# Optimization experiments

Measured on AMD Instinct MI355X. Metric: run time of the kernel, lower is better.

## Reference

```python
"""One layer of a hybrid decoder trunk (Hymba-style parallel head groups).

Per layer:
  h  = RMSNorm(x)
  [diff-attn q/k/v | retention q/k/v/gate] = h @ W_in   (one combined projection)
  A  = differential attention (4 heads, ALiBi, causal) -> per-head RMSNorm * (1 - lambda_init)
  R  = multi-scale retention (4 heads, chunkwise recurrent, causal) -> per-head RMSNorm * swish(gate)
  x  = x + concat(A, R) @ W_o
  x  = x + CrossAttn(RMSNorm(x), RMSNorm(mem))   (4 heads over 256 memory tokens)
  x  = x + SwiGLU(RMSNorm(x))
out = RMSNorm_final(x)

Inputs: x (BATCH, SEQ, D_MODEL), mem (BATCH, 256, D_MODEL), per-layer weights stacked on a
leading DEPTH axis. Output: (BATCH, SEQ, D_MODEL).
"""
import math
import jax, jax.numpy as jnp
from jax import lax
import numpy as np

D_MODEL = 2048
BATCH = 4
SEQ = 2048
DEPTH = 1

MEM_LEN = 256
DA_HEADS = 4
DA_HEAD_DIM = 128
DA_V_DIM = 2 * DA_HEAD_DIM
RET_HEADS = 4
RET_QK_DIM = 128
RET_V_DIM = 256
MIX_WIDTH = DA_HEADS * DA_V_DIM + RET_HEADS * RET_V_DIM
COL_SIZES = (
    DA_HEADS * 2 * DA_HEAD_DIM,
    DA_HEADS * 2 * DA_HEAD_DIM,
    DA_HEADS * DA_V_DIM,
    RET_HEADS * RET_QK_DIM,
    RET_HEADS * RET_QK_DIM,
    RET_HEADS * RET_V_DIM,
    RET_HEADS * RET_V_DIM,
)
IN_COLS = sum(COL_SIZES)
XATTN_HEADS = 4
XATTN_HEAD_DIM = D_MODEL // XATTN_HEADS
D_FF = ((8 * D_MODEL + 3 * 256 - 1) // (3 * 256)) * 256
BLOCK = 128
CHUNK = 128
NORM_EPS = 1e-6
NEG_INF = -1e30


def rmsnorm(x, g=None, eps=NORM_EPS):
    x32 = x.astype(jnp.float32)
    y = x32 * lax.rsqrt(jnp.mean(x32 * x32, axis=-1, keepdims=True) + eps)
    if g is not None:
        y = y * g.astype(jnp.float32)
    return y.astype(x.dtype)


def alibi_slopes(n_heads):
    return jnp.asarray(2.0 ** (-8.0 * np.arange(1, n_heads + 1) / n_heads), dtype=jnp.float32)


def retention_log_gammas(n_heads):
    return jnp.asarray(np.log(1.0 - 2.0 ** (-5.0 - np.arange(n_heads))), dtype=jnp.float32)


def split_cols(p):
    out, start = [], 0
    for size in COL_SIZES:
        out.append(p[..., start:start + size])
        start += size
    return out


def diff_attention(q, k, v, lam, slopes):
    """q, k: (B,S,H,2,d); v: (B,S,H,2d); causal, ALiBi on both maps. -> (B,S,H,2d)"""
    b, s, h, _, d = q.shape
    nb = s // BLOCK
    scale = d ** -0.5
    qb = q.reshape(b, nb, BLOCK, h, 2, d).transpose(1, 0, 2, 3, 4, 5)
    kpos = jnp.arange(s)
    lam32 = lam.astype(jnp.float32)

    def one_block(args):
        qi, i = args
        qpos = i * BLOCK + jnp.arange(BLOCK)
        sc = jnp.einsum('bqhcd,bkhcd->bhcqk', qi, k).astype(jnp.float32) * scale
        dist = (qpos[:, None] - kpos[None, :]).astype(jnp.float32)
        bias = -slopes[:, None, None, None] * dist
        sc = jnp.where(dist >= 0, sc + bias, NEG_INF)
        p = jax.nn.softmax(sc, axis=-1)
        a = p[:, :, 0] - lam32 * p[:, :, 1]
        return jnp.einsum('bhqk,bkhe->bqhe', a.astype(v.dtype), v)

    out = lax.map(one_block, (qb, jnp.arange(nb)))
    return out.transpose(1, 0, 2, 3, 4).reshape(b, s, h, v.shape[-1])


def retention(q, k, v, log_gamma):
    """Chunkwise-recurrent multi-scale retention. q,k: (B,S,H,dk); v: (B,S,H,dv) -> (B,S,H,dv)"""
    b, s, h, dk = q.shape
    dv = v.shape[-1]
    n = s // CHUNK
    f32 = jnp.float32
    qc = q.astype(f32).reshape(b, n, CHUNK, h, dk).transpose(1, 0, 2, 3, 4)
    kc = (k.astype(f32) * dk ** -0.5).reshape(b, n, CHUNK, h, dk).transpose(1, 0, 2, 3, 4)
    vc = v.astype(f32).reshape(b, n, CHUNK, h, dv).transpose(1, 0, 2, 3, 4)
    idx = jnp.arange(CHUNK, dtype=f32)
    diff = idx[:, None] - idx[None, :]
    intra = jnp.where(diff >= 0, jnp.exp(log_gamma[:, None, None] * jnp.maximum(diff, 0.0)), 0.0)
    q_decay = jnp.exp(log_gamma[None, :] * (idx[:, None] + 1.0))[None, :, :, None]
    k_decay = jnp.exp(log_gamma[None, :] * (CHUNK - 1.0 - idx[:, None]))[None, :, :, None]
    chunk_decay = jnp.exp(log_gamma * CHUNK)[None, :, None, None]

    def step(state, inp):
        qi, ki, vi = inp
        scores = jnp.einsum('bihd,bjhd->bhij', qi, ki) * intra
        inner = jnp.einsum('bhij,bjhe->bihe', scores, vi)
        cross = jnp.einsum('bihd,bhde->bihe', qi, state) * q_decay
        new_state = state * chunk_decay + jnp.einsum('bjhd,bjhe->bhde', ki * k_decay, vi)
        return new_state, inner + cross

    state0 = jnp.zeros((b, h, dk, dv), f32)
    _, out = lax.scan(step, state0, (qc, kc, vc))
    return out.transpose(1, 0, 2, 3, 4).reshape(b, s, h, dv).astype(q.dtype)


def setup_inputs(seed: int = 0) -> dict:
    key = jax.random.key(seed)
    ks = jax.random.split(key, 24)
    f32 = jnp.float32

    def w(k, shape, fan_in):
        return jax.random.normal(k, shape, f32) * fan_in ** -0.5

    def gain(k, shape):
        return 1.0 + 0.02 * jax.random.normal(k, shape, f32)

    return {
        "x": jax.random.normal(ks[0], (BATCH, SEQ, D_MODEL), f32),
        "mem": jax.random.normal(ks[1], (BATCH, MEM_LEN, D_MODEL), f32),
        "norm_mix_g": gain(ks[2], (DEPTH, D_MODEL)),
        "w_in": w(ks[3], (DEPTH, D_MODEL, IN_COLS), D_MODEL),
        "lambda_q1": 0.1 * jax.random.normal(ks[4], (DEPTH, DA_HEAD_DIM), f32),
        "lambda_k1": 0.1 * jax.random.normal(ks[5], (DEPTH, DA_HEAD_DIM), f32),
        "lambda_q2": 0.1 * jax.random.normal(ks[6], (DEPTH, DA_HEAD_DIM), f32),
        "lambda_k2": 0.1 * jax.random.normal(ks[7], (DEPTH, DA_HEAD_DIM), f32),
        "da_subln_g": gain(ks[8], (DEPTH, DA_V_DIM)),
        "w_o": w(ks[9], (DEPTH, MIX_WIDTH, D_MODEL), MIX_WIDTH),
        "norm_x_g": gain(ks[10], (DEPTH, D_MODEL)),
        "norm_mem_g": gain(ks[11], (DEPTH, D_MODEL)),
        "w_xq": w(ks[12], (DEPTH, D_MODEL, D_MODEL), D_MODEL),
        "w_xk": w(ks[13], (DEPTH, D_MODEL, D_MODEL), D_MODEL),
        "w_xv": w(ks[14], (DEPTH, D_MODEL, D_MODEL), D_MODEL),
        "w_xo": w(ks[15], (DEPTH, D_MODEL, D_MODEL), D_MODEL),
        "norm_ffn_g": gain(ks[16], (DEPTH, D_MODEL)),
        "w_gate": w(ks[17], (DEPTH, D_MODEL, D_FF), D_MODEL),
        "w_up": w(ks[18], (DEPTH, D_MODEL, D_FF), D_MODEL),
        "w_down": w(ks[19], (DEPTH, D_FF, D_MODEL), D_FF),
        "norm_f_g": gain(ks[20], (D_MODEL,)),
    }


def reference(x, mem, norm_mix_g, w_in, lambda_q1, lambda_k1, lambda_q2, lambda_k2,
              da_subln_g, w_o, norm_x_g, norm_mem_g, w_xq, w_xk, w_xv, w_xo,
              norm_ffn_g, w_gate, w_up, w_down, norm_f_g):
    b, s, _ = x.shape
    slopes = alibi_slopes(DA_HEADS)
    log_gamma = retention_log_gammas(RET_HEADS)
    for l in range(DEPTH):
        lam_init = 0.8 - 0.6 * math.exp(-0.3 * l)
        h = rmsnorm(x, norm_mix_g[l])
        proj = h @ w_in[l]
        dq, dk, dv, rq, rk, rv, rg = split_cols(proj)
        lam = (jnp.exp(jnp.sum(lambda_q1[l] * lambda_k1[l]))
               - jnp.exp(jnp.sum(lambda_q2[l] * lambda_k2[l])) + lam_init)
        da = diff_attention(dq.reshape(b, s, DA_HEADS, 2, DA_HEAD_DIM),
                            dk.reshape(b, s, DA_HEADS, 2, DA_HEAD_DIM),
                            dv.reshape(b, s, DA_HEADS, DA_V_DIM), lam, slopes)
        da = rmsnorm(da, da_subln_g[l]) * (1.0 - lam_init)
        ret = retention(rq.reshape(b, s, RET_HEADS, RET_QK_DIM),
                        rk.reshape(b, s, RET_HEADS, RET_QK_DIM),
                        rv.reshape(b, s, RET_HEADS, RET_V_DIM), log_gamma)
        ret = rmsnorm(ret).reshape(b, s, RET_HEADS * RET_V_DIM) * jax.nn.silu(rg)
        mixed = jnp.concatenate([da.reshape(b, s, DA_HEADS * DA_V_DIM), ret], axis=-1)
        x = x + mixed @ w_o[l]
        hx = rmsnorm(x, norm_x_g[l])
        hm = rmsnorm(mem, norm_mem_g[l])
        xq = (hx @ w_xq[l]).reshape(b, s, XATTN_HEADS, XATTN_HEAD_DIM)
        xk = (hm @ w_xk[l]).reshape(b, MEM_LEN, XATTN_HEADS, XATTN_HEAD_DIM)
        xv = (hm @ w_xv[l]).reshape(b, MEM_LEN, XATTN_HEADS, XATTN_HEAD_DIM)
        sc = jnp.einsum('bqhd,bkhd->bhqk', xq, xk).astype(jnp.float32) * XATTN_HEAD_DIM ** -0.5
        p = jax.nn.softmax(sc, axis=-1).astype(x.dtype)
        xo = jnp.einsum('bhqk,bkhd->bqhd', p, xv).reshape(b, s, D_MODEL)
        x = x + xo @ w_xo[l]
        hf = rmsnorm(x, norm_ffn_g[l])
        x = x + (jax.nn.silu(hf @ w_gate[l]) * (hf @ w_up[l])) @ w_down[l]
    return rmsnorm(x, norm_f_g)
```

## Files before the change

### kernel.hip

```cpp
#include <hip/hip_runtime.h>
#include <cstdio>
#include <cstdint>
namespace pg8 {
#define PG8_LAS __attribute__((address_space(3)))
typedef unsigned short bf16_t;
typedef short bf16x8 __attribute__((ext_vector_type(8)));
typedef float f32x4 __attribute__((ext_vector_type(4)));
typedef unsigned u32x4 __attribute__((ext_vector_type(4)));
constexpr int BM = 256, BK = 64, HALF = 128, HTB = HALF * BK * 2  , STAGE_BYTES = 8 * HTB, NXCD = 8, WGM = 8;

__host__ __device__ __forceinline__ int lds_byte(int r, int c) { const int st = (r >> 4) * 2 + (c >> 5), rr = r & 15, cc = c & 31, ob = rr * 64 + cc * 2; return st * 1024 + (ob ^ (((ob >> 9) & 1) << 5)); }
__host__ __device__ __forceinline__ void stage_rc(int b, int& R, int& C) { const int st = b / 1024, sb = b % 1024, swz = sb ^ (((sb >> 9) & 1) << 5); R = (st >> 1) * 16 + swz / 64; C = (st & 1) * 32 + (swz % 64) / 2; }
__host__ __device__ __forceinline__ int perm32(int rho) { const int n = rho >> 4, i = rho & 15; return 8 * (i >> 2) + 4 * n + (i & 3); }

struct Unit { int pm, pn; };
struct Gemm { const bf16_t* A; const bf16_t* Bt; int M, N, K; };

struct StaticOrder {
    int nM, nN, nwg, G, c;
    __host__ __device__ void init(int M, int N, int G_, int c_) { nM = M / BM; nN = N / BM; nwg = nM * nN; G = G_; c = c_; }
    __host__ __device__ bool next(int i, Unit& u) const {
        const long L = (long)i * G + c; if (L >= nwg) return false;
        int wgid = (int)L; { const int q = nwg / NXCD, r = nwg % NXCD, xcd = wgid % NXCD, off = wgid / NXCD; wgid = (xcd < r ? xcd * (q + 1) : r * (q + 1) + (xcd - r) * q) + off; }
        const int nig = WGM * nN, gid = wgid / nig, fm = gid * WGM, gsz = (nM - fm) < WGM ? (nM - fm) : WGM;
        u.pm = fm + ((wgid % nig) % gsz); u.pn = (wgid % nig) / gsz; return true;
    }
    __device__ __forceinline__ void a_ready(const Unit&) const {}
    __device__ __forceinline__ void done(const Unit&) const {}
};

__device__ __forceinline__ unsigned cvt_pk_bf16(float lo, float hi) { unsigned r; asm volatile("v_cvt_pk_bf16_f32 %0, %1, %2" : "=v"(r) : "v"(lo), "v"(hi)); return r; }
typedef float f32x2 __attribute__((ext_vector_type(2)));
struct OneUnit { int pm, pn;
    __device__ __forceinline__ bool next(int i, Unit& u) const { if (i != 0) return false; u.pm = pm; u.pn = pn; return true; }
    __device__ __forceinline__ void a_ready(const Unit&) const {}
    __device__ __forceinline__ void done(const Unit&) const {}
};
typedef unsigned u32x2 __attribute__((ext_vector_type(2)));
struct EpiBf16 {
    static constexpr bool PERM = true, AFTER_DRAIN = false;
    bf16_t* O; int ldc;
    __device__ __forceinline__ void operator()(const f32x4 (&acc)[2][2][4][2], const Unit& u, int wr, int wc, int fr, int fq) const {
        const int row0 = u.pm * BM + wr * 64 + fr, col0 = u.pn * BM + wc * 32 + 8 * fq;
#pragma unroll
        for (int ai = 0; ai < 2; ++ai)
#pragma unroll
            for (int m = 0; m < 4; ++m) { bf16_t* rowp = O + (size_t)(row0 + ai * HALF + m * 16) * ldc + col0;
#pragma unroll
                for (int bj = 0; bj < 2; ++bj) { const f32x4 v0 = acc[ai][bj][m][0], v1 = acc[ai][bj][m][1];
                    u32x4 w; w.x = cvt_pk_bf16(v0[0], v0[1]); w.y = cvt_pk_bf16(v0[2], v0[3]); w.z = cvt_pk_bf16(v1[0], v1[1]); w.w = cvt_pk_bf16(v1[2], v1[3]);
                    *(u32x4*)(rowp + bj * HALF) = w; } }
    }
};
struct EpiScaleBf16 {
    static constexpr bool PERM = true, AFTER_DRAIN = false;
    bf16_t* O; int ldc; const float* ssq;
    __device__ __forceinline__ void operator()(const f32x4 (&acc)[2][2][4][2], const Unit& u, int wr, int wc, int fr, int fq) const {
        const int row0 = u.pm * BM + wr * 64 + fr, col0 = u.pn * BM + wc * 32 + 8 * fq;
#pragma unroll
        for (int ai = 0; ai < 2; ++ai)
#pragma unroll
            for (int m = 0; m < 4; ++m) { const int row = row0 + ai * HALF + m * 16; bf16_t* rowp = O + (size_t)row * ldc + col0;
                const float r = 1.0f / sqrtf(ssq[row] * (1.0f / 2048.0f) + 1e-6f);
#pragma unroll
                for (int bj = 0; bj < 2; ++bj) { const f32x4 v0 = acc[ai][bj][m][0] * r, v1 = acc[ai][bj][m][1] * r;
                    u32x4 w; w.x = cvt_pk_bf16(v0[0], v0[1]); w.y = cvt_pk_bf16(v0[2], v0[3]); w.z = cvt_pk_bf16(v1[0], v1[1]); w.w = cvt_pk_bf16(v1[2], v1[3]);
                    *(u32x4*)(rowp + bj * HALF) = w; } }
    }
};
__device__ __forceinline__ float silu_f(float g) { return g * __builtin_amdgcn_rcpf(1.0f + __builtin_amdgcn_exp2f(-1.4426950408889634f * g)); }
struct EpiSwiGLU {
    static constexpr bool PERM = true, AFTER_DRAIN = false;
    bf16_t* O; int ldc; const float* ssq;
    __device__ __forceinline__ void operator()(const f32x4 (&acc)[2][2][4][2], const Unit& u, int wr, int wc, int fr, int fq) const {
        const int row0 = u.pm * BM + wr * 64 + fr, col0 = u.pn * HALF + wc * 32 + 8 * fq;
#pragma unroll
        for (int ai = 0; ai < 2; ++ai)
#pragma unroll
            for (int m = 0; m < 4; ++m) { const int row = row0 + ai * HALF + m * 16; bf16_t* rowp = O + (size_t)row * ldc + col0;
                const float r = 1.0f / sqrtf(ssq[row] * (1.0f / 2048.0f) + 1e-6f);
                float h[8];
#pragma unroll
                for (int n = 0; n < 2; ++n)
#pragma unroll
                    for (int j = 0; j < 4; ++j) { const float g = acc[ai][0][m][n][j] * r, up = acc[ai][1][m][n][j] * r; h[n * 4 + j] = silu_f(g) * up; }
                u32x4 w; w.x = cvt_pk_bf16(h[0], h[1]); w.y = cvt_pk_bf16(h[2], h[3]); w.z = cvt_pk_bf16(h[4], h[5]); w.w = cvt_pk_bf16(h[6], h[7]);
                *(u32x4*)rowp = w; }
    }
};
struct EpiRes {
    static constexpr bool PERM = false, AFTER_DRAIN = false;
    const float* base; float* out; bf16_t* xb; float* ssq; int ldc;
    __device__ __forceinline__ void operator()(const f32x4 (&acc)[2][2][4][2], const Unit& u, int wr, int wc, int fr, int fq) const {
        const int row0 = u.pm * BM + wr * 64 + fr, col0 = u.pn * BM + wc * 32 + 4 * fq;
#pragma unroll
        for (int ai = 0; ai < 2; ++ai)
#pragma unroll
            for (int m = 0; m < 4; ++m) { const int row = row0 + ai * HALF + m * 16; const size_t off = (size_t)row * ldc + col0; float s = 0.f;
#pragma unroll
                for (int bj = 0; bj < 2; ++bj)
#pragma unroll
                    for (int n = 0; n < 2; ++n) { const size_t o2 = off + bj * HALF + n * 16; const f32x4 v = *(const f32x4*)(base + o2) + acc[ai][bj][m][n];
                        *(f32x4*)(out + o2) = v; s += (v[0] * v[0] + v[1] * v[1]) + (v[2] * v[2] + v[3] * v[3]);
                        if (xb) { u32x2 w; w.x = cvt_pk_bf16(v[0], v[1]); w.y = cvt_pk_bf16(v[2], v[3]); *(u32x2*)(xb + o2) = w; } }
                s += __int_as_float(__builtin_amdgcn_ds_swizzle(__float_as_int(s), (16 << 10) | 0x1f)); { auto rr = __builtin_amdgcn_permlane32_swap(__float_as_uint(s), __float_as_uint(s), false, false); s = __uint_as_float(rr[0]) + __uint_as_float(rr[1]); }
                if (fq == 0) atomicAdd(ssq + row, s);
                if (m & 1) asm volatile("" ::: "memory"); }
    }
};
template <class Epi, class Sched, bool ALIGN_EPI = false, bool SP2 = false>
__device__ __forceinline__ void gemm_phase(PG8_LAS unsigned char* lds, const Gemm g, const Sched& S, const Epi& E, const int wave_id) {
    int lane_; asm volatile("v_mbcnt_lo_u32_b32 %0, -1, 0\n\tv_mbcnt_hi_u32_b32 %0, -1, %0" : "=v"(lane_)); const int tid_ = wave_id * 64 + lane_;
    const int tid = tid_, wid = wave_id, lane = tid & 63, wr = wid >> 2, wc = wid & 3, fr = lane & 15, fq = lane >> 4;
    const int K = g.K, nt = K / BK;
    unsigned voffA[2], voffB[2];
#pragma unroll
    for (int i = 0; i < 2; ++i) { int R, C; stage_rc(tid * 16 + i * 8192, R, C); const int Rb = Epi::PERM ? ((R & ~31) + perm32(R & 31)) : R;
        voffA[i] = (unsigned)(R * K + C) * 2u; voffB[i] = (unsigned)(Rb * K + C) * 2u; }
    const size_t kstep = (size_t)(BK * 2);
    const size_t hstep = (size_t)HALF * K * 2;
    const size_t tstep = 2 * hstep;
    const unsigned ldsw = (unsigned)wid * 1024u;
    const int aoff = lds_byte(wr * 64 + fr, fq * 8), boff = lds_byte(wc * 32 + fr, fq * 8);
#define PG8_SA(b, h) (((b) * 2 + (h)) * HTB)
#define PG8_SB(b, h) ((4 + (b) * 2 + (h)) * HTB)
#define PG8_STAGE(bufoff, gbase, voff) do { _Pragma("unroll") for (int _i = 0; _i < 2; ++_i) \
        __builtin_amdgcn_global_load_lds((const unsigned*)((const char*)(gbase) + (voff)[_i]), (PG8_LAS unsigned*)(lds + (bufoff) + ldsw + _i * 8192), 16, 0, 0); } while (0)
#define PG8_LDA(dst, b, h) do { _Pragma("unroll") for (int m = 0; m < 4; ++m) _Pragma("unroll") for (int k = 0; k < 2; ++k) dst[m][k] = *(const PG8_LAS bf16x8*)(lds + PG8_SA(b, h) + aoff + m * 2048 + k * 1024); } while (0)
#define PG8_LDB(dst, b, h) do { _Pragma("unroll") for (int n = 0; n < 2; ++n) _Pragma("unroll") for (int k = 0; k < 2; ++k) dst[n][k] = *(const PG8_LAS bf16x8*)(lds + PG8_SB(b, h) + boff + n * 2048 + k * 1024); } while (0)
#define PG8_MMA(ai, bj, At, Bt) do { __builtin_amdgcn_s_setprio(1); _Pragma("unroll") for (int m = 0; m < 4; ++m) _Pragma("unroll") for (int n = 0; n < 2; ++n) _Pragma("unroll") for (int k = 0; k < 2; ++k) \
        acc[ai][bj][m][n] = __builtin_amdgcn_mfma_f32_16x16x32_bf16(Bt[n][k], At[m][k], acc[ai][bj][m][n], 0, 0, 0); __builtin_amdgcn_s_setprio(0); } while (0)
#define PG8_WAIT_V(n) asm volatile("s_waitcnt vmcnt(" #n ")" ::: "memory")
#define PG8_WAIT_L(n) asm volatile("s_waitcnt lgkmcnt(" #n ")" ::: "memory")
#define PG8_BAR __builtin_amdgcn_s_barrier()
#define PG8_SCHED __builtin_amdgcn_sched_barrier(0)
    Unit cur, nxt; int ui = 0;
    if (!S.next(0, cur)) return;
    f32x4 acc[2][2][4][2];
#pragma unroll
    for (int a = 0; a < 2; ++a)
#pragma unroll
        for (int b = 0; b < 2; ++b)
#pragma unroll
            for (int m = 0; m < 4; ++m)
#pragma unroll
                for (int n = 0; n < 2; ++n) acc[a][b][m][n] = (f32x4){0.f, 0.f, 0.f, 0.f};
    bf16x8 At[4][2], B0[2][2], B1[2][2];
    const char* cA = (const char*)g.A + (size_t)cur.pm * tstep; const char* cB = (const char*)g.Bt + (size_t)cur.pn * tstep;
    S.a_ready(cur);
    if constexpr (SP2) {
        PG8_STAGE(PG8_SB(0, 0), cB, voffB); PG8_STAGE(PG8_SB(0, 1), cB + hstep, voffB); PG8_STAGE(PG8_SA(0, 0), cA, voffA); PG8_STAGE(PG8_SA(0, 1), cA + hstep, voffA);
        if (wr == 1) PG8_BAR;
        PG8_WAIT_V(2); PG8_BAR;
        PG8_STAGE(PG8_SB(1, 0), cB + kstep, voffB); PG8_STAGE(PG8_SA(1, 0), cA + kstep, voffA); PG8_STAGE(PG8_SB(1, 1), cB + hstep + kstep, voffB);
        PG8_WAIT_V(6); PG8_BAR;
    } else {
        PG8_STAGE(PG8_SB(0, 0), cB, voffB); PG8_STAGE(PG8_SA(0, 0), cA, voffA); PG8_STAGE(PG8_SB(0, 1), cB + hstep, voffB); PG8_STAGE(PG8_SA(0, 1), cA + hstep, voffA);
        if (wr == 1) PG8_BAR;
        PG8_WAIT_V(4); PG8_BAR;
        PG8_STAGE(PG8_SB(1, 0), cB + kstep, voffB); PG8_STAGE(PG8_SA(1, 0), cA + kstep, voffA); PG8_STAGE(PG8_SB(1, 1), cB + hstep + kstep, voffB);
        PG8_WAIT_V(6); PG8_BAR;
    }
    for (;;) {
        const bool has_next = S.next(ui + 1, nxt);
        const char* nA = has_next ? (const char*)g.A + (size_t)nxt.pm * tstep : cA; const char* nB = has_next ? (const char*)g.Bt + (size_t)nxt.pn * tstep : cB;
        for (int t = 0; t < nt; t += 2) {
            const bool last = (t == nt - 2);
            const char* a1 = cA + (size_t)(t + 1) * kstep;
            const char* a2 = last ? nA : cA + (size_t)(t + 2) * kstep; const char* b2 = last ? nB : cB + (size_t)(t + 2) * kstep;
            const char* a3 = a2 + kstep; const char* b3 = b2 + kstep;
            if (last && has_next) S.a_ready(nxt);
            if constexpr (SP2) {
            PG8_LDB(B0, 0, 0); PG8_LDB(B1, 0, 1); PG8_SCHED; PG8_LDA(At, 0, 0); PG8_STAGE(PG8_SA(1, 1), a1 + hstep, voffA);
            PG8_WAIT_V(8); PG8_WAIT_L(0); PG8_BAR; PG8_MMA(0, 0, At, B0); PG8_MMA(0, 1, At, B1); PG8_BAR; PG8_SCHED;
            PG8_LDA(At, 0, 1); PG8_STAGE(PG8_SB(0, 0), b2, voffB); PG8_STAGE(PG8_SB(0, 1), b2 + hstep, voffB); PG8_STAGE(PG8_SA(0, 0), a2, voffA);
            PG8_WAIT_V(8); PG8_WAIT_L(0); PG8_BAR; PG8_MMA(1, 0, At, B0); PG8_MMA(1, 1, At, B1); PG8_BAR; PG8_SCHED;
            PG8_LDB(B0, 1, 0); PG8_LDB(B1, 1, 1); PG8_SCHED; PG8_LDA(At, 1, 0); PG8_STAGE(PG8_SA(0, 1), a2 + hstep, voffA);
            PG8_WAIT_V(8); PG8_WAIT_L(0); PG8_BAR; PG8_MMA(0, 0, At, B0); PG8_MMA(0, 1, At, B1); PG8_BAR; PG8_SCHED;
            PG8_LDA(At, 1, 1); PG8_STAGE(PG8_SB(1, 0), b3, voffB); PG8_STAGE(PG8_SB(1, 1), b3 + hstep, voffB); PG8_STAGE(PG8_SA(1, 0), a3, voffA);
            PG8_WAIT_V(8); PG8_WAIT_L(0); PG8_BAR; PG8_MMA(1, 0, At, B0); PG8_MMA(1, 1, At, B1); PG8_BAR; PG8_SCHED;
            } else {
            PG8_LDB(B0, 0, 0); PG8_SCHED; PG8_LDA(At, 0, 0); PG8_STAGE(PG8_SA(1, 1), a1 + hstep, voffA);
            PG8_WAIT_L(8); PG8_BAR; PG8_WAIT_L(0); PG8_MMA(0, 0, At, B0); PG8_BAR; PG8_SCHED;
            PG8_LDB(B1, 0, 1); PG8_STAGE(PG8_SB(0, 0), b2, voffB);
            PG8_BAR; PG8_WAIT_L(0); PG8_MMA(0, 1, At, B1); PG8_BAR;
            PG8_LDA(At, 0, 1); PG8_STAGE(PG8_SA(0, 0), a2, voffA);
            PG8_BAR; PG8_WAIT_L(0); PG8_MMA(1, 0, At, B0); PG8_BAR; PG8_SCHED;
            PG8_STAGE(PG8_SB(0, 1), b2 + hstep, voffB);
            PG8_WAIT_V(6); PG8_BAR; PG8_MMA(1, 1, At, B1); PG8_BAR;
            PG8_LDB(B0, 1, 0); PG8_SCHED; PG8_LDA(At, 1, 0); PG8_STAGE(PG8_SA(0, 1), a2 + hstep, voffA);
            PG8_WAIT_L(8); PG8_BAR; PG8_WAIT_L(0); PG8_MMA(0, 0, At, B0); PG8_BAR; PG8_SCHED;
            PG8_LDB(B1, 1, 1); PG8_STAGE(PG8_SB(1, 0), b3, voffB);
            PG8_BAR; PG8_WAIT_L(0); PG8_MMA(0, 1, At, B1); PG8_BAR;
            PG8_LDA(At, 1, 1); PG8_STAGE(PG8_SA(1, 0), a3, voffA);
            PG8_BAR; PG8_WAIT_L(0); PG8_MMA(1, 0, At, B0); PG8_BAR; PG8_SCHED;
            PG8_STAGE(PG8_SB(1, 1), b3 + hstep, voffB);
            PG8_WAIT_V(6); PG8_BAR; PG8_MMA(1, 1, At, B1); PG8_BAR;
            }
        }
        if constexpr (ALIGN_EPI) { if (wr == 0) PG8_BAR; }
        if constexpr (!Epi::AFTER_DRAIN) { int l2_; asm volatile("v_mbcnt_lo_u32_b32 %0, -1, 0\n\tv_mbcnt_hi_u32_b32 %0, -1, %0" : "=v"(l2_)); E(acc, cur, wr, wc, l2_ & 15, l2_ >> 4); S.done(cur); }
        if (!has_next) break;
#pragma unroll
        for (int a = 0; a < 2; ++a)
#pragma unroll
            for (int b = 0; b < 2; ++b)
#pragma unroll
                for (int m = 0; m < 4; ++m)
#pragma unroll
                    for (int n = 0; n < 2; ++n) acc[a][b][m][n] = (f32x4){0.f, 0.f, 0.f, 0.f};
        cur = nxt; cA = nA; cB = nB; ++ui;
        if constexpr (ALIGN_EPI) { if (wr == 1) PG8_BAR; }
    }
    PG8_WAIT_V(0);
    if constexpr (!ALIGN_EPI) { if (wr == 0) PG8_BAR; }
    PG8_BAR;
    if constexpr (Epi::AFTER_DRAIN) { E.fused(acc, cur, wr, wc, fr, fq, lds, wid, lane); S.done(cur); }
#undef PG8_SA
#undef PG8_SB
#undef PG8_STAGE
#undef PG8_LDA
#undef PG8_LDB
#undef PG8_MMA
#undef PG8_WAIT_V
#undef PG8_WAIT_L
#undef PG8_BAR
#undef PG8_SCHED
}
}

constexpr int NWAVES = 8;
constexpr int BATCH = 4, SEQ = 2048, DM = 2048, MTOK = BATCH * SEQ, MEMLEN = 256, MMEM = BATCH * MEMLEN, INC = 6144, DFF = 5632;
constexpr float NORM_EPS = 1e-6f;
constexpr size_t MiB = 1u << 20;
constexpr size_t WS_CTL = 0, CTL_ZERO_BYTES = 64 * 1024;
constexpr size_t WS_SSQ = 1 * MiB;
constexpr size_t WS_WIN = 2 * MiB, WS_WO = 26 * MiB, WS_WXQ = 34 * MiB, WS_WXKV = 42 * MiB, WS_WXO = 58 * MiB, WS_WGU = 66 * MiB, WS_WD = 110 * MiB;
constexpr size_t WS_HM = 132 * MiB, WS_XKV = 136 * MiB;
constexpr size_t WS_B = 144 * MiB;
constexpr size_t WS_C = 176 * MiB;
constexpr size_t WS_A = 208 * MiB;
constexpr size_t WS_END = 304 * MiB;
constexpr int CW_BAR = 4096, CW_Q = 8192;
constexpr int RING_OFF = 0, RING_BYTES = 131072;
constexpr int NAIVE_WAVE_BYTES = 17408;
constexpr int LDSCTL_OFF = 143360, MISC_OFF = LDSCTL_OFF + 320;
constexpr int LDS_BYTES = 147456;
static_assert(NWAVES * NAIVE_WAVE_BYTES <= LDSCTL_OFF && MISC_OFF + 128 <= LDS_BYTES, "LDS map");

#define GAS __attribute__((address_space(1)))
#define LAS __attribute__((address_space(3)))
typedef unsigned short bf16;
typedef unsigned v4u __attribute__((ext_vector_type(4)));
typedef unsigned v2u __attribute__((ext_vector_type(2)));
typedef float f32x4 __attribute__((ext_vector_type(4)));
typedef GAS unsigned gu32;
#define RLX_AGENT __ATOMIC_RELAXED, __HIP_MEMORY_SCOPE_AGENT
// ... 309 lines not shown
#pragma unroll
        for (int r = 0; r < 16; ++r)
#pragma unroll
            for (int d0 = 0; d0 < 4; ++d0) Ow[(size_t)crow(r, hi) * DM + d0 * 32] = (bf16)f2bf(o[d0][r]);
        asm volatile("s_waitcnt vmcnt(0)" ::: "memory"); __syncthreads();
    }
}

template <int MODE> __device__ __forceinline__ void causal_stage(LAS unsigned char* buf, const bf16* PROJ, int b, int h, int j, int wid, unsigned vk0, unsigned vk1, unsigned vv) {
    const char* base = (const char*)(PROJ + (size_t)(b * SEQ + 64 * j) * INC);
#pragma unroll
    for (int t = 0; t < 2; ++t) { const int n = 2 * wid + t; const size_t ro = (size_t)(8 * wid + 4 * t) * (INC * 2); const unsigned vk = t ? vk1 : vk0;
        if (MODE == 0) { glds16(base + ro + (1024 + h * 256) * 2 + vk, buf + n * 1024); glds16(base + ro + (1024 + h * 256 + 128) * 2 + vk, buf + 16384 + n * 1024); }
        else glds16(base + ro + (3584 + h * 128) * 2 + vk, buf + n * 1024); }
#pragma unroll
    for (int t = 0; t < 4; ++t) { const int n = 4 * wid + t;
        glds16(base + (size_t)((wid >> 1) * 16 + (wid & 1) * 4) * (INC * 2) + ((MODE == 0 ? 2048 : 4096) + h * 256 + 64 * t) * 2 + vv, buf + (MODE == 0 ? 32768 : 16384) + n * 1024); }
}
template <int MODE> __device__ __forceinline__ void causal_unit(LAS unsigned char* L, const bf16* PROJ, bf16* MIX, const float* subg, float lam, int b, int h, int i, const int wid) {
    constexpr int TILE_BYTES = MODE == 0 ? 65536 : 49152, V_OFF = MODE == 0 ? 32768 : 16384;
    constexpr float NEG = -1.0e30f, LOG2E = 1.4426950408889634f, C = 0.08838834764831845f * LOG2E;
    const int lane = lane_id_fresh();
    const int r32 = lane & 31, hi = lane >> 5;
    const int w4 = MODE == 0 ? (wid & 3) : wid, comp = MODE == 0 ? (wid >> 2) : 0;
    const int R0 = (MODE == 0 ? 128 : 256) * i + 32 * w4, NT = (MODE == 0 ? 2 : 4) * (i + 1), qpos = R0 + r32;
    const bf16* Qw = PROJ + (size_t)(b * SEQ + qpos) * INC + (MODE == 0 ? h * 256 + comp * 128 : 3072 + h * 128) + hi * 8;
    bf16x8 qr[8];
#pragma unroll
    for (int d0 = 0; d0 < 8; ++d0) qr[d0] = *(const bf16x8*)(Qw + d0 * 16);
    const float slope2 = __uint_as_float(__builtin_amdgcn_readfirstlane(__float_as_uint(MODE == 0 ? __builtin_amdgcn_exp2f(-2.0f * (float)(h + 1)) * LOG2E : -__builtin_amdgcn_logf(1.0f - __builtin_amdgcn_exp2f(-5.0f - (float)h)))));
    float m = NEG, l = 0.f; f32x16 o[8];
#pragma unroll
    for (int d0 = 0; d0 < 8; ++d0) o[d0] = f32x16{};
    LAS float* al = (LAS float*)(L + 131072 + 256 * wid); LAS float* li = al + 32;
    const int vb = v_rd_base(lane);
    unsigned vk0, vk1, vv; stage_voffs(lane, (unsigned)(INC * 2), vk0, vk1, vv);
    causal_stage<MODE>(L, PROJ, b, h, 0, wid, vk0, vk1, vv);
    asm volatile("s_waitcnt vmcnt(0)" ::: "memory"); __syncthreads();
#pragma unroll 1
    for (int j = 0; j < NT; ++j) {
        LAS unsigned char* cur = L + (j & 1) * TILE_BYTES; LAS unsigned char* nxt = L + ((j + 1) & 1) * TILE_BYTES;
        if (j + 1 < NT) causal_stage<MODE>(nxt, PROJ, b, h, j + 1, wid, vk0, vk1, vv);
        const LAS unsigned char* Kt = cur + comp * 16384; const LAS unsigned char* Vt = cur + V_OFF + vb;
#pragma unroll
        for (int hf = 0; hf < 2; ++hf) {
            const int k0 = 64 * j + 32 * hf;
            if (k0 <= R0 + 31) {
                f32x16 p = f32x16{};
                int kx = (r32 & 7) << 4; asm volatile("" : "+v"(kx));
                const LAS unsigned char* Kr = Kt + (32 * hf + r32) * 256;
#pragma unroll
                for (int d0 = 0; d0 < 8; ++d0) { const int cb = (d0 * 16 + hi * 8) * 2;
                    const bf16x8 kf = *(const LAS bf16x8*)(Kr + (cb ^ kx));
                    p = __builtin_amdgcn_mfma_f32_32x32x16_bf16(kf, qr[d0], p, 0, 0, 0); }
                const bool diag = k0 + 31 > R0;
                const float tb = slope2 * (float)(k0 + 4 * hi - qpos);
                if (MODE == 0) {
#pragma unroll
                    for (int r = 0; r < 16; ++r) p[r] = fmaf(p[r], C, tb + slope2 * (float)((r & 3) + 8 * (r >> 2)));
                    if (diag) {
#pragma unroll
                        for (int r = 0; r < 16; ++r) if (k0 + crow(r, hi) > qpos) p[r] = NEG;
                    }
                    float pmax = p[0];
#pragma unroll
                    for (int r = 1; r < 16; ++r) pmax = fmaxf(pmax, p[r]);
                    pmax = halfmax(pmax);
                    const float mn = fmaxf(m, pmax), alpha = __builtin_amdgcn_exp2f(m - mn); m = mn;
                    float ps = 0.f;
#pragma unroll
                    for (int r = 0; r < 16; ++r) { p[r] = __builtin_amdgcn_exp2f(p[r] - mn); ps += p[r]; }
                    l = l * alpha + ps;
                    if (__any(alpha < 1.0f)) {
                        if (hi == 0) al[r32] = alpha;
                        asm volatile("s_waitcnt lgkmcnt(0)" ::: "memory");
#pragma unroll
                        for (int r = 0; r < 16; ++r) { const float a = al[crow(r, hi)];
#pragma unroll
                            for (int d0 = 0; d0 < 8; ++d0) o[d0][r] *= a; }
                    }
                } else {
#pragma unroll
                    for (int r = 0; r < 16; ++r) p[r] = p[r] * 0.08838834764831845f * __builtin_amdgcn_exp2f(tb + slope2 * (float)((r & 3) + 8 * (r >> 2)));
                    if (diag) {
#pragma unroll
                        for (int r = 0; r < 16; ++r) if (k0 + crow(r, hi) > qpos) p[r] = 0.f;
                    }
                }
                bf16x8 pa0, pa1;
                ATT_PK4(p, 0, pa0); ATT_PK4(p, 8, pa1);
#pragma unroll
                for (int d0 = 0; d0 < 8; ++d0) {
#define ATT_VF(ks) ({ const s16x4 lo_ = vtr(Vt + d0 * 512 + (ks) * 8192), hh_ = vtr(Vt + d0 * 512 + (ks) * 8192 + 4096); (bf16x8){lo_[0], lo_[1], lo_[2], lo_[3], hh_[0], hh_[1], hh_[2], hh_[3]}; })
                    const bf16x8 v0 = ATT_VF(2 * hf), v1 = ATT_VF(2 * hf + 1);
#undef ATT_VF
                    o[d0] = __builtin_amdgcn_mfma_f32_32x32x16_bf16(pa0, v0, o[d0], 0, 0, 0);
                    o[d0] = __builtin_amdgcn_mfma_f32_32x32x16_bf16(pa1, v1, o[d0], 0, 0, 0); }
            }
        }
        asm volatile("s_waitcnt vmcnt(0)" ::: "memory"); __syncthreads();
    }
    float sc[16];
    if (MODE == 0) {
        l = halfsum(l);
        float lamv = lam; asm volatile("" : "+v"(lamv));
        if (hi == 0) li[r32] = (comp == 0 ? 1.0f : lamv + 0.2f) / l;
        asm volatile("s_waitcnt lgkmcnt(0)" ::: "memory");
#pragma unroll
        for (int r = 0; r < 16; ++r) sc[r] = li[crow(r, hi)];
        LAS float* EX = (LAS float*)L + (size_t)(w4 * 32) * 256 + r32;
        if (comp == 1) {
#pragma unroll
            for (int r = 0; r < 16; ++r)
#pragma unroll
                for (int d0 = 0; d0 < 8; ++d0) EX[crow(r, hi) * 256 + d0 * 32] = o[d0][r] * sc[r];
        }
        asm volatile("s_waitcnt lgkmcnt(0)" ::: "memory"); __syncthreads();
        if (comp == 0) {
#pragma unroll
            for (int r = 0; r < 16; ++r)
#pragma unroll
                for (int d0 = 0; d0 < 8; ++d0) o[d0][r] = o[d0][r] * sc[r] - EX[crow(r, hi) * 256 + d0 * 32];
        }
    }
    if (MODE == 1 || comp == 0) {
#pragma unroll
        for (int r = 0; r < 16; ++r) { float s = 0.f;
#pragma unroll
            for (int d0 = 0; d0 < 8; ++d0) s += o[d0][r] * o[d0][r];
            s += swz_xor<1>(s); s += swz_xor<2>(s); s += swz_xor<4>(s); s += swz_xor<8>(s); s += swz_xor<16>(s);
            sc[r] = (MODE == 0 ? 0.8f : 1.0f) / sqrtf(s * (1.0f / 256.0f) + NORM_EPS); }
        const size_t orow = (size_t)(b * SEQ + R0);
        if (MODE == 0) {
            float g[8];
#pragma unroll
            for (int d0 = 0; d0 < 8; ++d0) g[d0] = subg[d0 * 32 + r32];
            bf16* Ow = MIX + orow * DM + h * 256 + r32;
#pragma unroll
            for (int r = 0; r < 16; ++r)
#pragma unroll
                for (int d0 = 0; d0 < 8; ++d0) Ow[(size_t)crow(r, hi) * DM + d0 * 32] = (bf16)f2bf(o[d0][r] * sc[r] * g[d0]);
        } else {
            bf16* Ow = MIX + orow * DM + 1024 + h * 256 + r32; const bf16* Gw = PROJ + orow * INC + 5120 + h * 256 + r32;
#pragma unroll
            for (int r = 0; r < 16; ++r)
#pragma unroll
                for (int d0 = 0; d0 < 8; ++d0) { const float gt = bf2f(Gw[(size_t)crow(r, hi) * INC + d0 * 32]);
                    Ow[(size_t)crow(r, hi) * DM + d0 * 32] = (bf16)f2bf(o[d0][r] * sc[r] * (gt * __builtin_amdgcn_rcpf(1.0f + __builtin_amdgcn_exp2f(-LOG2E * gt)))); }
        }
    }
}
__device__ __forceinline__ int p2_class(int k) { const unsigned long long T0 = 0x3d509b2aeb635cfULL, T1 = 0x403110e44994d4ULL; return (int)(((k < 12 ? T0 : T1) >> (5 * (k < 12 ? k : k - 12))) & 31ULL); }
}
#ifndef PROBE_P0
#define PROBE_P0 1
#endif
#ifndef PROBE_P2
#define PROBE_P2 1
#endif
#ifndef PROBE_P4
#define PROBE_P4 1
#endif
#ifndef PROBE_P5
#define PROBE_P5 1
#endif
#ifndef PROBE_P7
#define PROBE_P7 1
#endif
struct Args { const float* in[21]; float* out; unsigned char* ws; };
__global__ void __launch_bounds__(NWAVES * 64, 2) mega_fwd(Args args) {
    extern __shared__ __attribute__((aligned(16))) unsigned char lds[];
    LAS unsigned char* L = (LAS unsigned char*)lds;
    volatile LAS unsigned* MISC = (volatile LAS unsigned*)(L + MISC_OFF);
    const int wave = __builtin_amdgcn_readfirstlane((int)threadIdx.x >> 6);
#define MY_LANE() lane_id_fresh()
    const int G = gridDim.x; const int bx = blockIdx.x; const int vcu = (G % 8 == 0) ? (bx % 8) * (G / 8) + bx / 8 : bx;
    unsigned char* ws = args.ws;
    gu32* ctl = (gu32*)(ws + WS_CTL);
    const float* x = args.in[0]; const float* mem = args.in[1];
    float* out = args.out;
    bf16* Win_t = (bf16*)(ws + WS_WIN); bf16* Wo_t = (bf16*)(ws + WS_WO); bf16* Wxq_t = (bf16*)(ws + WS_WXQ); bf16* Wxkv_t = (bf16*)(ws + WS_WXKV);
    bf16* Wxo_t = (bf16*)(ws + WS_WXO); bf16* Wgu_t = (bf16*)(ws + WS_WGU); bf16* Wd_t = (bf16*)(ws + WS_WD);
    bf16* HM = (bf16*)(ws + WS_HM); bf16* XKV = (bf16*)(ws + WS_XKV); bf16* XB = (bf16*)(ws + WS_B); bf16* MIX = (bf16*)(ws + WS_C);
    bf16* PROJ = (bf16*)(ws + WS_A); bf16* XQ = (bf16*)(ws + WS_A); bf16* XO = (bf16*)(ws + WS_A + 32 * MiB); bf16* HFF = (bf16*)(ws + WS_A);
    float* ssq1 = (float*)(ws + WS_SSQ); float* ssq2 = ssq1 + MTOK; float* ssq3 = ssq2 + MTOK;
    for (int u = (int)threadIdx.x; u < (LDS_BYTES - LDSCTL_OFF) / 4; u += NWAVES * 64) ((LAS unsigned*)(L + LDSCTL_OFF))[u] = 0u;
    __syncthreads();
    XcdBarrier bar = xcd_barrier_post((unsigned*)(ctl + CW_BAR), MISC + 8);
    const int gw = vcu * NWAVES + wave, NGW = G * NWAVES;

    for (int rep_ = 0; rep_ < PROBE_P0; ++rep_) {
        LAS float* scr = (LAS float*)(L + RING_OFF + wave * 16384);
        const int lane = MY_LANE(), tid = wave * 64 + lane;
        constexpr int I_IN = (DM / 64) * (INC / 32), I_SQ = (DM / 64) * (DM / 32), I_FF = (DM / 64) * (DFF / 32), I_DN = (DFF / 64) * (DM / 32);
        constexpr int NITEMS = I_IN + 5 * I_SQ;
        for (int it = gw; it < NITEMS; it += NGW) {
            int r = it;
            if (r < I_IN) { p0_transpose_item(args.in[3], DM, INC, Win_t, 0, 0, nullptr, scr, r, lane); continue; } r -= I_IN;
            if (r < I_SQ) { p0_transpose_item(args.in[9], DM, DM, Wo_t, 0, 0, nullptr, scr, r, lane); continue; } r -= I_SQ;
            if (r < I_SQ) { p0_transpose_item(args.in[12], DM, DM, Wxq_t, 0, 0, args.in[10], scr, r, lane); continue; } r -= I_SQ;
            if (r < I_SQ) { p0_transpose_item(args.in[13], DM, DM, Wxkv_t, 0, 0, nullptr, scr, r, lane); continue; } r -= I_SQ;
            if (r < I_SQ) { p0_transpose_item(args.in[14], DM, DM, Wxkv_t, 0, DM, nullptr, scr, r, lane); continue; } r -= I_SQ;
            p0_transpose_item(args.in[15], DM, DM, Wxo_t, 0, 0, nullptr, scr, r, lane);
        }
        for (int m = gw; m < MTOK; m += NGW) rms_row_to_bf16(x + (size_t)m * DM, args.in[2], XB + (size_t)m * DM, lane);
        for (int m = gw; m < MMEM; m += NGW) rms_row_to_bf16(mem + (size_t)m * DM, args.in[11], HM + (size_t)m * DM, lane);
        for (int i = bx * (NWAVES * 64) + tid; i < 3 * MTOK; i += G * NWAVES * 64) ssq1[i] = 0.f;
    }
    xcd_barrier(bar);

    {
        pg8::Gemm g{XB, Win_t, MTOK, INC, DM}; pg8::StaticOrder S; S.init(MTOK, INC, G, bx);
        pg8::EpiBf16 E{PROJ, INC};
        pg8::gemm_phase<pg8::EpiBf16, pg8::StaticOrder, true, true>(L + RING_OFF, g, S, E, wave);
    }
    xcd_barrier(bar);

    {
        float lam;
        { int l2 = MY_LANE(); asm volatile("" : "+v"(l2));
          const float a1 = args.in[4][l2] * args.in[5][l2] + args.in[4][l2 + 64] * args.in[5][l2 + 64];
          const float a2 = args.in[6][l2] * args.in[7][l2] + args.in[6][l2 + 64] * args.in[7][l2 + 64];
          lam = __uint_as_float(__builtin_amdgcn_readfirstlane(__float_as_uint(__expf(wave_sum(a1)) - __expf(wave_sum(a2))))); }
        for (int rep_ = 0; rep_ < PROBE_P2; ++rep_)
        for (;;) {
            __syncthreads();
            unsigned qa = MISC_OFF; asm volatile("" : "+v"(qa));
            if (wave == 0 && MY_LANE() == 0) *(volatile LAS unsigned*)(L + qa) = __hip_atomic_fetch_add((unsigned*)(ctl + CW_Q + 64 * rep_), 1u, __ATOMIC_RELAXED, __HIP_MEMORY_SCOPE_AGENT);
            __syncthreads();
            const int u0 = __builtin_amdgcn_readfirstlane((int)*(volatile LAS unsigned*)(L + qa));
            if (u0 >= 64 + 384) break;
            if (u0 < 64) {
                pg8::Gemm g{HM, Wxkv_t, MMEM, 2 * DM, DM}; pg8::OneUnit S{u0 & 3, u0 >> 2};
                pg8::EpiBf16 E{XKV, 2 * DM};
                pg8::gemm_phase<pg8::EpiBf16, pg8::OneUnit, true, true>(L + RING_OFF, g, S, E, wave);
                continue;
            }
            const int u = u0 - 64;
            const int cls = att::p2_class(u >> 4), bh = u & 15;
            if (cls < 16) att::causal_unit<0>(L, PROJ, MIX, args.in[8], lam, bh >> 2, bh & 3, cls, wave);
            else att::causal_unit<1>(L, PROJ, MIX, nullptr, 0.f, bh >> 2, bh & 3, cls - 16, wave);
        }
    }
    xcd_barrier(bar);

    {
        pg8::Gemm g{MIX, Wo_t, MTOK, DM, DM}; pg8::StaticOrder S; S.init(MTOK, DM, G, bx);
        pg8::EpiRes E{x, out, XB, ssq1, DM};
        pg8::gemm_phase<pg8::EpiRes, pg8::StaticOrder, true, true>(L + RING_OFF, g, S, E, wave);
    }
    xcd_barrier(bar);

    for (int rep_ = 0; rep_ < PROBE_P4; ++rep_) {
        pg8::Gemm g{XB, Wxq_t, MTOK, DM, DM}; pg8::StaticOrder S; S.init(MTOK, DM, G, bx);
        pg8::EpiScaleBf16 E{XQ, DM, ssq1};
        pg8::gemm_phase<pg8::EpiScaleBf16, pg8::StaticOrder, true, true>(L + RING_OFF, g, S, E, wave);
    }
    xcd_barrier(bar);

    {
        for (int rep_ = 0; rep_ < PROBE_P5; ++rep_)
        if ((vcu & 1) == 0) { const int u = vcu >> 1, bh = u >> 3; att::xattn_unit(L, XQ, XKV, XO, bh >> 2, bh & 3, u & 7, wave); }
        else {
            LAS float* scr = (LAS float*)(L + RING_OFF + wave * 16384); const int lane = MY_LANE();
            constexpr int I_FF = (DM / 64) * (DFF / 32);
            for (int it = (vcu >> 1) * NWAVES + wave; it < 2 * I_FF; it += (G / 2) * NWAVES) {
                if (it < I_FF) p0_transpose_item(args.in[17], DM, DFF, Wgu_t, 1, 0, args.in[16], scr, it, lane);
                else p0_transpose_item(args.in[18], DM, DFF, Wgu_t, 2, 0, args.in[16], scr, it - I_FF, lane);
            }
        }
    }
    xcd_barrier(bar);

    {
        pg8::Gemm g{XO, Wxo_t, MTOK, DM, DM}; pg8::StaticOrder S; S.init(MTOK, DM, G, bx);
        pg8::EpiRes E{out, out, XB, ssq2, DM};
        pg8::gemm_phase<pg8::EpiRes, pg8::StaticOrder, true, true>(L + RING_OFF, g, S, E, wave);
    }
    xcd_barrier(bar);

    for (int rep_ = 0; rep_ < PROBE_P7; ++rep_) {
        pg8::Gemm g{XB, Wgu_t, MTOK, 2 * DFF, DM}; pg8::StaticOrder S; S.init(MTOK, 2 * DFF, G, bx);
        pg8::EpiSwiGLU E{HFF, DFF, ssq2};
        pg8::gemm_phase<pg8::EpiSwiGLU, pg8::StaticOrder, true, true>(L + RING_OFF, g, S, E, wave);
        if (rep_ == 0 && bx >= 128) {
            LAS float* scr = (LAS float*)(L + RING_OFF + wave * 16384); const int lane = MY_LANE();
            constexpr int I_DN = (DFF / 64) * (DM / 32);
            for (int it = (bx - 128) * NWAVES + wave; it < I_DN; it += 128 * NWAVES) p0_transpose_item(args.in[19], DFF, DM, Wd_t, 0, 0, nullptr, scr, it, lane);
        }
    }
    xcd_barrier(bar);

    {
        pg8::Gemm g{HFF, Wd_t, MTOK, DM, DFF}; pg8::StaticOrder S; S.init(MTOK, DM, G, bx);
        pg8::EpiRes E{out, out, nullptr, ssq3, DM};
        pg8::gemm_phase<pg8::EpiRes, pg8::StaticOrder, true, true>(L + RING_OFF, g, S, E, wave);
    }
    xcd_barrier(bar);

    int lane9 = MY_LANE(); asm volatile("" : "+v"(lane9));
    for (int m = gw; m < MTOK; m += NGW) {
        const float r = 1.0f / sqrtf(ssq3[m] * (1.0f / DM) + NORM_EPS);
        f32x4* xr = (f32x4*)(out + (size_t)m * DM) + lane9; const f32x4* gr = (const f32x4*)args.in[20] + lane9;
#pragma unroll
        for (int j = 0; j < 8; ++j) { const f32x4 v = xr[64 * j]; const f32x4 gg = gr[64 * j]; xr[64 * j] = v * r * gg; }
    }
}

extern "C" void kernel_launch(void* const* d_in, const int* in_sizes, int n_in, void* d_out, int out_size, void* d_ws, size_t ws_size, hipStream_t stream) {
    static int grid = 0;
    if (grid == 0) {
        if (n_in != 21 || in_sizes[0] != MTOK * DM || out_size != MTOK * DM || ws_size < WS_END) { fprintf(stderr, "kernel_launch: unexpected shapes / workspace (n_in %d, ws %zu)\n", n_in, ws_size); grid = -1; return; }
        int dev = 0, cus = 0, per_cu = 0;
        if (hipGetDevice(&dev) != hipSuccess || hipDeviceGetAttribute(&cus, hipDeviceAttributeMultiprocessorCount, dev) != hipSuccess) { grid = -1; return; }
        if (hipFuncSetAttribute((const void*)mega_fwd, hipFuncAttributeMaxDynamicSharedMemorySize, LDS_BYTES) != hipSuccess) { fprintf(stderr, "kernel_launch: hipFuncSetAttribute failed\n"); grid = -1; return; }
        if (hipOccupancyMaxActiveBlocksPerMultiprocessor(&per_cu, (const void*)mega_fwd, NWAVES * 64, LDS_BYTES) != hipSuccess || per_cu < 1) { fprintf(stderr, "kernel_launch: occupancy query reports %d blocks per CU\n", per_cu); (void)hipGetLastError(); grid = -1; return; }
        grid = cus;
    }
    if (grid < 0) return;
    if (hipMemsetAsync((char*)d_ws + WS_CTL, 0, CTL_ZERO_BYTES, stream) != hipSuccess) return;
    Args a{};
    for (int i = 0; i < 21; ++i) a.in[i] = (const float*)d_in[i];
    a.out = (float*)d_out; a.ws = (unsigned char*)d_ws;
    hipLaunchKernelGGL(mega_fwd, dim3(grid), dim3(NWAVES * 64), LDS_BYTES, stream, a);
}
```

Measured before the change: 1.177 ms.

## Carry the residual stream in bf16 between GEMM epilogues instead of fp32

Adds a residual epilogue, EpiResB, that reads the residual base either as fp32 or as bf16, writes only a bf16 copy of the updated stream with 16-byte stores, and uses a permuted B layout. The W_o, cross-attn output and down-projection epilogues now keep the residual stream in the bf16 XB buffer instead of round-tripping the fp32 out buffer. The final RMSNorm reads from bf16. This removes fp32 residual reads and writes between phases, but rounds the residual to bf16 at every step, which lowers accuracy. It also wraps two phases in PROBE repeat loops that default to one iteration.

```diff
diff --git a/kernel.hip b/kernel.hip
--- a/kernel.hip
+++ b/kernel.hip
@@ -103,6 +103,31 @@
                     for (int n = 0; n < 2; ++n) { const size_t o2 = off + bj * HALF + n * 16; const f32x4 v = *(const f32x4*)(base + o2) + acc[ai][bj][m][n];
                         *(f32x4*)(out + o2) = v; s += (v[0] * v[0] + v[1] * v[1]) + (v[2] * v[2] + v[3] * v[3]);
                         if (xb) { u32x2 w; w.x = cvt_pk_bf16(v[0], v[1]); w.y = cvt_pk_bf16(v[2], v[3]); *(u32x2*)(xb + o2) = w; } }
+                s += __int_as_float(__builtin_amdgcn_ds_swizzle(__float_as_int(s), (16 << 10) | 0x1f)); { auto rr = __builtin_amdgcn_permlane32_swap(__float_as_uint(s), __float_as_uint(s), false, false); s = __uint_as_float(rr[0]) + __uint_as_float(rr[1]); }
+                if (fq == 0) atomicAdd(ssq + row, s);
+                if (m & 1) asm volatile("" ::: "memory"); }
+    }
+};
+
+template <bool BASE_F32> struct EpiResB {
+    static constexpr bool PERM = true, AFTER_DRAIN = false;
+    const float* basef; const bf16_t* baseb; bf16_t* xo; float* ssq; int ldc;
+    __device__ __forceinline__ void operator()(const f32x4 (&acc)[2][2][4][2], const Unit& u, int wr, int wc, int fr, int fq) const {
+        const int row0 = u.pm * BM + wr * 64 + fr, col0 = u.pn * BM + wc * 32 + 8 * fq;
+#pragma unroll
+        for (int ai = 0; ai < 2; ++ai)
+#pragma unroll
+            for (int m = 0; m < 4; ++m) { const int row = row0 + ai * HALF + m * 16; const size_t off = (size_t)row * ldc + col0; float s = 0.f;
+#pragma unroll
+                for (int bj = 0; bj < 2; ++bj) { const size_t o2 = off + bj * HALF; f32x4 b0, b1;
+                    if (BASE_F32) { b0 = *(const f32x4*)(basef + o2); b1 = *(const f32x4*)(basef + o2 + 4); }
+                    else { const u32x4 w = *(const u32x4*)(baseb + o2);
+                        b0 = (f32x4){__uint_as_float(w.x << 16), __uint_as_float(w.x & 0xffff0000u), __uint_as_float(w.y << 16), __uint_as_float(w.y & 0xffff0000u)};
+                        b1 = (f32x4){__uint_as_float(w.z << 16), __uint_as_float(w.z & 0xffff0000u), __uint_as_float(w.w << 16), __uint_as_float(w.w & 0xffff0000u)}; }
+                    const f32x4 v0 = b0 + acc[ai][bj][m][0], v1 = b1 + acc[ai][bj][m][1];
+                    s += ((v0[0] * v0[0] + v0[1] * v0[1]) + (v0[2] * v0[2] + v0[3] * v0[3])) + ((v1[0] * v1[0] + v1[1] * v1[1]) + (v1[2] * v1[2] + v1[3] * v1[3]));
+                    u32x4 w; w.x = cvt_pk_bf16(v0[0], v0[1]); w.y = cvt_pk_bf16(v0[2], v0[3]); w.z = cvt_pk_bf16(v1[0], v1[1]); w.w = cvt_pk_bf16(v1[2], v1[3]);
+                    *(u32x4*)(xo + o2) = w; }
                 s += __int_as_float(__builtin_amdgcn_ds_swizzle(__float_as_int(s), (16 << 10) | 0x1f)); { auto rr = __builtin_amdgcn_permlane32_swap(__float_as_uint(s), __float_as_uint(s), false, false); s = __uint_as_float(rr[0]) + __uint_as_float(rr[1]); }
                 if (fq == 0) atomicAdd(ssq + row, s);
                 if (m & 1) asm volatile("" ::: "memory"); }
@@ -718,6 +743,12 @@
 }
 __device__ __forceinline__ int p2_class(int k) { const unsigned long long T0 = 0x3d509b2aeb635cfULL, T1 = 0x403110e44994d4ULL; return (int)(((k < 12 ? T0 : T1) >> (5 * (k < 12 ? k : k - 12))) & 31ULL); }
 }
+#ifndef PROBE_P1
+#define PROBE_P1 1
+#endif
+#ifndef PROBE_P3
+#define PROBE_P3 1
+#endif
 #ifndef PROBE_P0
 #define PROBE_P0 1
 #endif
@@ -775,7 +806,7 @@
     }
     xcd_barrier(bar);
 
-    {
+    for (int rep_ = 0; rep_ < PROBE_P1; ++rep_) {
         pg8::Gemm g{XB, Win_t, MTOK, INC, DM}; pg8::StaticOrder S; S.init(MTOK, INC, G, bx);
         pg8::EpiBf16 E{PROJ, INC};
         pg8::gemm_phase<pg8::EpiBf16, pg8::StaticOrder, true, true>(L + RING_OFF, g, S, E, wave);
@@ -810,10 +841,10 @@
     }
     xcd_barrier(bar);
 
-    {
+    for (int rep_ = 0; rep_ < PROBE_P3; ++rep_) {
         pg8::Gemm g{MIX, Wo_t, MTOK, DM, DM}; pg8::StaticOrder S; S.init(MTOK, DM, G, bx);
-        pg8::EpiRes E{x, out, XB, ssq1, DM};
-        pg8::gemm_phase<pg8::EpiRes, pg8::StaticOrder, true, true>(L + RING_OFF, g, S, E, wave);
+        pg8::EpiResB<true> E{x, nullptr, XB, rep_ == 0 ? ssq1 : ssq1 + 3 * MTOK, DM};
+        pg8::gemm_phase<pg8::EpiResB<true>, pg8::StaticOrder, true, true>(L + RING_OFF, g, S, E, wave);
     }
     xcd_barrier(bar);
 
@@ -840,8 +871,8 @@
 
     {
         pg8::Gemm g{XO, Wxo_t, MTOK, DM, DM}; pg8::StaticOrder S; S.init(MTOK, DM, G, bx);
-        pg8::EpiRes E{out, out, XB, ssq2, DM};
-        pg8::gemm_phase<pg8::EpiRes, pg8::StaticOrder, true, true>(L + RING_OFF, g, S, E, wave);
+        pg8::EpiResB<false> E{nullptr, XB, XB, ssq2, DM};
+        pg8::gemm_phase<pg8::EpiResB<false>, pg8::StaticOrder, true, true>(L + RING_OFF, g, S, E, wave);
     }
     xcd_barrier(bar);
 
@@ -859,17 +890,18 @@
 
     {
         pg8::Gemm g{HFF, Wd_t, MTOK, DM, DFF}; pg8::StaticOrder S; S.init(MTOK, DM, G, bx);
-        pg8::EpiRes E{out, out, nullptr, ssq3, DM};
-        pg8::gemm_phase<pg8::EpiRes, pg8::StaticOrder, true, true>(L + RING_OFF, g, S, E, wave);
+        pg8::EpiResB<false> E{nullptr, XB, XB, ssq3, DM};
+        pg8::gemm_phase<pg8::EpiResB<false>, pg8::StaticOrder, true, true>(L + RING_OFF, g, S, E, wave);
     }
     xcd_barrier(bar);
 
     int lane9 = MY_LANE(); asm volatile("" : "+v"(lane9));
     for (int m = gw; m < MTOK; m += NGW) {
         const float r = 1.0f / sqrtf(ssq3[m] * (1.0f / DM) + NORM_EPS);
-        f32x4* xr = (f32x4*)(out + (size_t)m * DM) + lane9; const f32x4* gr = (const f32x4*)args.in[20] + lane9;
-#pragma unroll
-        for (int j = 0; j < 8; ++j) { const f32x4 v = xr[64 * j]; const f32x4 gg = gr[64 * j]; xr[64 * j] = v * r * gg; }
+        const v4u* xr = (const v4u*)(XB + (size_t)m * DM) + lane9; f32x4* orow = (f32x4*)(out + (size_t)m * DM) + 2 * lane9; const f32x4* gr = (const f32x4*)args.in[20] + 2 * lane9;
+#pragma unroll
+        for (int j = 0; j < 4; ++j) { const v4u w = xr[64 * j]; const f32x4 g0 = gr[128 * j], g1 = gr[128 * j + 1];
+            orow[128 * j] = (f32x4){bflo(w.x), bfhi(w.x), bflo(w.y), bfhi(w.y)} * r * g0; orow[128 * j + 1] = (f32x4){bflo(w.z), bfhi(w.z), bflo(w.w), bfhi(w.w)} * r * g1; }
     }
 }
 
```

New measurement: 1.107 ms. -5.9%, faster.
